# Optimization experiments

Hardware: AMD Instinct MI355X
Metric: run time of the kernel (lower is better)

## Reference

```python
"""Two-layer interleaved hybrid streaming-encoder trunk (chunk-causal, CHUNK = 64 frames).

Layer i uses token mixer (i mod 2):
  mixer 0: chunked spatial gating unit (gMLP style), 128-position blocks, 8 channel groups,
           each with its own block-causal 128x128 position-mixing matrix.
  mixer 1: multi-head latent attention (DeepSeek-V3 style) with low-rank q / kv latents and a
           decoupled rotary key shared by all heads; block-causal chunk mask, 128-query sweep.
Every layer is a Conformer macaron:
  x += 1/2 SwiGLU(RMSNorm(x)); x += mixer(RMSNorm(x)); x += 1/2 SwiGLU(RMSNorm(x))
and the trunk ends with one RMSNorm.

Inputs:  x (BATCH, SEQ, D_MODEL) float32, positions (BATCH, SEQ) int32 absolute stream positions.
Output:  (BATCH, SEQ, D_MODEL).
"""
import jax, jax.numpy as jnp
from jax import lax

D_MODEL = 2048
BATCH = 2
SEQ = 8192
DEPTH = 2

CHUNK = 64
N_MIXERS = 2
N_A_LAYERS = (DEPTH + 1) // 2
N_B_LAYERS = DEPTH // 2
EPS = 1e-6

D_FF = 5632

SGU_BLOCK = 128
SGU_WIDTH = 2 * D_MODEL
SGU_GROUPS = 8
SGU_GROUP_DIM = SGU_WIDTH // SGU_GROUPS

MLA_HEADS = 16
Q_LORA = 512
KV_LORA = 512
QK_NOPE = 128
QK_ROPE = 64
V_DIM = 128
QK_DIM = QK_NOPE + QK_ROPE
ROPE_THETA = 10000.0
Q_BLOCK = 128


def rmsnorm(x, g):
    xf = x.astype(jnp.float32)
    y = xf * lax.rsqrt(jnp.mean(xf * xf, axis=-1, keepdims=True) + EPS)
    return (y * g.astype(jnp.float32)).astype(x.dtype)


def layernorm(x, g, b):
    xf = x.astype(jnp.float32)
    mu = jnp.mean(xf, axis=-1, keepdims=True)
    var = jnp.mean(jnp.square(xf - mu), axis=-1, keepdims=True)
    y = (xf - mu) * lax.rsqrt(var + EPS)
    return (y * g.astype(jnp.float32) + b.astype(jnp.float32)).astype(x.dtype)


def swiglu(h, w_in, w_out):
    gate, up = jnp.split(h @ w_in, 2, axis=-1)
    return (jax.nn.silu(gate) * up) @ w_out


def rope(x, positions):
    half = x.shape[-1] // 2
    inv_freq = 1.0 / (ROPE_THETA ** (jnp.arange(half, dtype=jnp.float32) / half))
    ang = positions.astype(jnp.float32)[..., None] * inv_freq
    cos = jnp.cos(ang)[:, :, None, :]
    sin = jnp.sin(ang)[:, :, None, :]
    xf = x.astype(jnp.float32)
    x1, x2 = xf[..., :half], xf[..., half:]
    out = jnp.concatenate([x1 * cos - x2 * sin, x1 * sin + x2 * cos], axis=-1)
    return out.astype(x.dtype)


def sgu_mixer(h, w_in, v_gain, v_bias, w_spatial, b_spatial, w_out):
    B, S, _ = h.shape
    uv = jax.nn.gelu(h @ w_in)
    u, v = jnp.split(uv, 2, axis=-1)
    v = layernorm(v, v_gain, v_bias)
    nb = S // SGU_BLOCK
    v = v.reshape(B, nb, SGU_BLOCK, SGU_GROUPS, SGU_GROUP_DIM)
    pos_chunk = jnp.arange(SGU_BLOCK) // CHUNK
    mask = pos_chunk[:, None] >= pos_chunk[None, :]
    ws = jnp.where(mask[None], w_spatial, jnp.zeros_like(w_spatial))
    mixed = jnp.einsum('gij,bnjgc->bnigc', ws, v)
    mixed = mixed + b_spatial.T[None, None, :, :, None]
    gated = u * mixed.reshape(B, S, SGU_WIDTH)
    return gated @ w_out


def mla_mixer(h, positions, w_in, q_norm_g, w_q_up, kv_norm_g, w_kv_up, w_out):
    B, S, _ = h.shape
    proj = h @ w_in
    q_lat, kv_lat, k_rope = jnp.split(proj, [Q_LORA, Q_LORA + KV_LORA], axis=-1)
    q = (rmsnorm(q_lat, q_norm_g) @ w_q_up).reshape(B, S, MLA_HEADS, QK_DIM)
    q = jnp.concatenate([q[..., :QK_NOPE], rope(q[..., QK_NOPE:], positions)], axis=-1)
    q = q * (QK_DIM ** -0.5)
    k_rope = rope(k_rope[:, :, None, :], positions)
    kv = (rmsnorm(kv_lat, kv_norm_g) @ w_kv_up).reshape(B, S, MLA_HEADS, QK_NOPE + V_DIM)
    k_nope, v = kv[..., :QK_NOPE], kv[..., QK_NOPE:]
    k = jnp.concatenate(
        [k_nope, jnp.broadcast_to(k_rope, (B, S, MLA_HEADS, QK_ROPE))], axis=-1)

    nq = S // Q_BLOCK
    q_blocks = q.reshape(B, nq, Q_BLOCK, MLA_HEADS, QK_DIM).transpose(1, 0, 2, 3, 4)
    key_chunk = jnp.arange(S) // CHUNK

    def attend(args):
        qb, idx = args
        q_chunk = (idx * Q_BLOCK + jnp.arange(Q_BLOCK)) // CHUNK
        mask = key_chunk[None, :] <= q_chunk[:, None]
        s = jnp.einsum('bqhd,bkhd->bhqk', qb, k).astype(jnp.float32)
        s = jnp.where(mask[None, None], s, -jnp.inf)
        p = jax.nn.softmax(s, axis=-1).astype(v.dtype)
        return jnp.einsum('bhqk,bkhd->bqhd', p, v)

    o = lax.map(attend, (q_blocks, jnp.arange(nq)))
    o = o.transpose(1, 0, 2, 3, 4).reshape(B, S, MLA_HEADS * V_DIM)
    return o @ w_out


def setup_inputs(seed: int = 0) -> dict:
    key = jax.random.key(seed)
    ks = jax.random.split(key, 24)

    def nrm(k, shape, scale):
        return jax.random.normal(k, shape, jnp.float32) * scale

    def gain(k, shape):
        return 1.0 + 0.02 * jax.random.normal(k, shape, jnp.float32)

    x = jax.random.normal(ks[0], (BATCH, SEQ, D_MODEL), jnp.float32)
    offset = jax.random.randint(ks[1], (BATCH, 1), 0, 4096, dtype=jnp.int32)
    positions = offset + jnp.arange(SEQ, dtype=jnp.int32)[None, :]
    return {
        "x": x,
        "positions": positions,
        "ln_ffn1": gain(ks[2], (DEPTH, D_MODEL)),
        "ffn1_w_in": nrm(ks[3], (DEPTH, D_MODEL, 2 * D_FF), D_MODEL ** -0.5),
        "ffn1_w_out": nrm(ks[4], (DEPTH, D_FF, D_MODEL), D_FF ** -0.5),
        "ln_mix": gain(ks[5], (DEPTH, D_MODEL)),
        "ln_ffn2": gain(ks[6], (DEPTH, D_MODEL)),
        "ffn2_w_in": nrm(ks[7], (DEPTH, D_MODEL, 2 * D_FF), D_MODEL ** -0.5),
        "ffn2_w_out": nrm(ks[8], (DEPTH, D_FF, D_MODEL), D_FF ** -0.5),
        "sgu_w_in": nrm(ks[9], (N_A_LAYERS, D_MODEL, 2 * SGU_WIDTH), D_MODEL ** -0.5),
        "sgu_v_gain": gain(ks[10], (N_A_LAYERS, SGU_WIDTH)),
        "sgu_v_bias": nrm(ks[11], (N_A_LAYERS, SGU_WIDTH), 0.02),
        "sgu_w_spatial": nrm(ks[12], (N_A_LAYERS, SGU_GROUPS, SGU_BLOCK, SGU_BLOCK), SGU_BLOCK ** -0.5),
        "sgu_b_spatial": gain(ks[13], (N_A_LAYERS, SGU_GROUPS, SGU_BLOCK)),
        "sgu_w_out": nrm(ks[14], (N_A_LAYERS, SGU_WIDTH, D_MODEL), SGU_WIDTH ** -0.5),
        "mla_w_in": nrm(ks[15], (N_B_LAYERS, D_MODEL, Q_LORA + KV_LORA + QK_ROPE), D_MODEL ** -0.5),
        "mla_q_norm": gain(ks[16], (N_B_LAYERS, Q_LORA)),
        "mla_w_q_up": nrm(ks[17], (N_B_LAYERS, Q_LORA, MLA_HEADS * QK_DIM), Q_LORA ** -0.5),
        "mla_kv_norm": gain(ks[18], (N_B_LAYERS, KV_LORA)),
        "mla_w_kv_up": nrm(ks[19], (N_B_LAYERS, KV_LORA, MLA_HEADS * (QK_NOPE + V_DIM)), KV_LORA ** -0.5),
        "mla_w_out": nrm(ks[20], (N_B_LAYERS, MLA_HEADS * V_DIM, D_MODEL), (MLA_HEADS * V_DIM) ** -0.5),
        "ln_final": gain(ks[21], (D_MODEL,)),
    }


def reference(x, positions, ln_ffn1, ffn1_w_in, ffn1_w_out, ln_mix, ln_ffn2, ffn2_w_in, ffn2_w_out,
              sgu_w_in, sgu_v_gain, sgu_v_bias, sgu_w_spatial, sgu_b_spatial, sgu_w_out,
              mla_w_in, mla_q_norm, mla_w_q_up, mla_kv_norm, mla_w_kv_up, mla_w_out, ln_final):
    for i in range(DEPTH):
        x = x + 0.5 * swiglu(rmsnorm(x, ln_ffn1[i]), ffn1_w_in[i], ffn1_w_out[i])
        h = rmsnorm(x, ln_mix[i])
        j = i // N_MIXERS
        if i % N_MIXERS == 0:
            x = x + sgu_mixer(h, sgu_w_in[j], sgu_v_gain[j], sgu_v_bias[j],
                              sgu_w_spatial[j], sgu_b_spatial[j], sgu_w_out[j])
        else:
            x = x + mla_mixer(h, positions, mla_w_in[j], mla_q_norm[j], mla_w_q_up[j],
                              mla_kv_norm[j], mla_w_kv_up[j], mla_w_out[j])
        x = x + 0.5 * swiglu(rmsnorm(x, ln_ffn2[i]), ffn2_w_in[i], ffn2_w_out[i])
    return rmsnorm(x, ln_final)
```

## Files before the change

kernel.hip:

```cpp
#include <hip/hip_runtime.h>
#include <hip/hip_cooperative_groups.h>
#include <cstdio>
#include <cstdint>
namespace cg = cooperative_groups;
constexpr int NWAVES = 8, NTHR = 512;
constexpr int M = 16384, SEQ = 8192, DM = 2048, FF = 5632, SW = 4096;
constexpr int NH = 16, QKD = 192, MLA_IN = 1088, MLA_INP = 1280, QUP_N = 3072, KVUP_N = 4096;
constexpr float EPS = 1e-6f;
constexpr float C2 = 0.07216878364870322f * 1.4426950408889634f;

constexpr size_t MiB = 1u << 20;
constexpr size_t WS_ROPE = 1 * MiB;
constexpr size_t WS_RSS = 5 * MiB, RSS_SZ = 131072, WS_QSS = WS_RSS + 7 * RSS_SZ, WS_KVSS = WS_QSS + RSS_SZ, WS_VSUM = WS_KVSS + RSS_SZ, WS_VSQ = WS_VSUM + RSS_SZ, WS_STAT_END = WS_VSQ + RSS_SZ;
constexpr size_t WS_WFI = 8 * MiB, WFI_SZ = 44 * MiB, WS_WFO = 184 * MiB, WFO_SZ = 22 * MiB;
constexpr size_t WS_WSI = 272 * MiB, WS_WSO = 304 * MiB, WS_WMI = 320 * MiB, WS_WQU = 325 * MiB, WS_WKV = 328 * MiB, WS_WMO = 332 * MiB;
constexpr size_t WS_XN = 340 * MiB, WS_BIG = 404 * MiB, WS_PROJ = 660 * MiB, WS_O = 700 * MiB, WS_KR = 764 * MiB, WS_END = 766 * MiB;
constexpr int LDS_BYTES = 147456;

#define GAS __attribute__((address_space(1)))
#define KARG_U64(i) (((const volatile unsigned long long __attribute__((address_space(4)))*)__builtin_amdgcn_kernarg_segment_ptr())[(i)])
#define KARG_PTR(i) ((const void*)(const GAS void*)KARG_U64(i))
#define KARG_INT(i) (((const volatile int __attribute__((address_space(4)))*)__builtin_amdgcn_kernarg_segment_ptr())[48 + (i)])
#define IN_F(i) ((const float*)KARG_PTR(i))
#define OUT_P ((float*)KARG_PTR(22))
// ... 225 lines not shown
            if (last) E.prefetch(lds + STAGE_BYTES, cur, wr, wid, lane);
            if constexpr (SP2) {
            PG8_LDB(B0, 0, 0); PG8_LDB(B1, 0, 1); PG8_SCHED; PG8_LDA(At, 0, 0); PG8_STAGE(PG8_SA(1, 1), a1 + hstepA, voffA);
            PG8_WAIT_V(8); PG8_WAIT_L(0); PG8_BAR; PG8_MMA(0, 0, At, B0); PG8_MMA(0, 1, At, B1); PG8_BAR; PG8_SCHED;
            PG8_LDA(At, 0, 1); PG8_STAGE(PG8_SB(0, 0), b2, voffB); PG8_STAGE(PG8_SB(0, 1), b2 + hstep, voffB); PG8_STAGE(PG8_SA(0, 0), a2, voffA);
            PG8_WAIT_V(8); PG8_WAIT_L(0); PG8_BAR; PG8_MMA(1, 0, At, B0); PG8_MMA(1, 1, At, B1); PG8_BAR; PG8_SCHED;
            PG8_LDB(B0, 1, 0); PG8_LDB(B1, 1, 1); PG8_SCHED; PG8_LDA(At, 1, 0); PG8_STAGE(PG8_SA(0, 1), a2 + hstepA, voffA);
            PG8_WAIT_V(8); PG8_WAIT_L(0); PG8_BAR; PG8_MMA(0, 0, At, B0); PG8_MMA(0, 1, At, B1); PG8_BAR; PG8_SCHED;
            PG8_LDA(At, 1, 1); PG8_STAGE(PG8_SB(1, 0), b3, voffB); PG8_STAGE(PG8_SB(1, 1), b3 + hstep, voffB); PG8_STAGE(PG8_SA(1, 0), a3, voffA);
            PG8_WAIT_V(8); PG8_WAIT_L(0); PG8_BAR; PG8_MMA(1, 0, At, B0); PG8_MMA(1, 1, At, B1); PG8_BAR; PG8_SCHED;
            } else {
            PG8_LDB(B0, 0, 0); PG8_SCHED; PG8_LDA(At, 0, 0); PG8_STAGE(PG8_SA(1, 1), a1 + hstepA, voffA);
            PG8_WAIT_L(8); PG8_BAR; PG8_WAIT_L(0); PG8_MMA(0, 0, At, B0); PG8_BAR; PG8_SCHED;
            PG8_LDB(B1, 0, 1); PG8_STAGE(PG8_SB(0, 0), b2, voffB);
            PG8_BAR; PG8_WAIT_L(0); PG8_MMA(0, 1, At, B1); PG8_BAR;
            PG8_LDA(At, 0, 1); PG8_STAGE(PG8_SA(0, 0), a2, voffA);
            PG8_BAR; PG8_WAIT_L(0); PG8_MMA(1, 0, At, B0); PG8_BAR; PG8_SCHED;
            PG8_STAGE(PG8_SB(0, 1), b2 + hstep, voffB);
            PG8_WAIT_V(6); PG8_BAR; PG8_MMA(1, 1, At, B1); PG8_BAR;
            PG8_LDB(B0, 1, 0); PG8_SCHED; PG8_LDA(At, 1, 0); PG8_STAGE(PG8_SA(0, 1), a2 + hstepA, voffA);
            PG8_WAIT_L(8); PG8_BAR; PG8_WAIT_L(0); PG8_MMA(0, 0, At, B0); PG8_BAR; PG8_SCHED;
            PG8_LDB(B1, 1, 1); PG8_STAGE(PG8_SB(1, 0), b3, voffB);
            PG8_BAR; PG8_WAIT_L(0); PG8_MMA(0, 1, At, B1); PG8_BAR;
            PG8_LDA(At, 1, 1); PG8_STAGE(PG8_SA(1, 0), a3, voffA);
            PG8_BAR; PG8_WAIT_L(0); PG8_MMA(1, 0, At, B0); PG8_BAR; PG8_SCHED;
            PG8_STAGE(PG8_SB(1, 1), b3 + hstep, voffB);
            PG8_WAIT_V(6); PG8_BAR; PG8_MMA(1, 1, At, B1); PG8_BAR;
            }
        }
        if constexpr (ALIGN_EPI) { if (wr == 0) PG8_BAR; }
        if constexpr (!Epi::AFTER_DRAIN) { E(acc, cur, wr, wc, fr, fq, lds + STAGE_BYTES, wid); S.done(cur); }
        if (!has_next) break;
#pragma unroll
        for (int a = 0; a < 2; ++a)
#pragma unroll
            for (int b = 0; b < 2; ++b)
#pragma unroll
                for (int m = 0; m < 4; ++m)
#pragma unroll
                    for (int n = 0; n < 2; ++n) acc[a][b][m][n] = (f32x4){0.f, 0.f, 0.f, 0.f};
        cur = nxt; cA = nA; cB = nB; ++ui;
        if constexpr (ALIGN_EPI) { if (wr == 1) PG8_BAR; }
    }
    PG8_WAIT_V(0);
    if constexpr (!ALIGN_EPI) { if (wr == 0) PG8_BAR; }
    PG8_BAR;
    if constexpr (Epi::AFTER_DRAIN) { E.fused(acc, cur, wr, wc, fr, fq, lds, wid, lane); S.done(cur); }
#undef PG8_SA
#undef PG8_SB
#undef PG8_STAGE
#undef PG8_LDA
#undef PG8_LDB
#undef PG8_MMA
#undef PG8_WAIT_V
#undef PG8_WAIT_L
#undef PG8_BAR
#undef PG8_SCHED
}
}

#ifndef MK_PER_PHASE
#define MK_PER_PHASE 0
#endif
#define LAS __attribute__((address_space(3)))
typedef unsigned short bf16;
typedef unsigned v4u __attribute__((ext_vector_type(4)));
typedef unsigned v2u __attribute__((ext_vector_type(2)));
typedef float f32x4 __attribute__((ext_vector_type(4)));
typedef float f32x2v __attribute__((ext_vector_type(2)));
typedef short bf16x8 __attribute__((ext_vector_type(8)));
typedef short s16x4 __attribute__((ext_vector_type(4)));
typedef float f32x16 __attribute__((ext_vector_type(16)));

__device__ __forceinline__ float wave_sum(float v) {
#pragma unroll
    for (int o = 1; o < 64; o <<= 1) v += __shfl_xor(v, o);
    return v;
}
__device__ __forceinline__ unsigned pk2(float lo, float hi) { return pg8::cvt_pk_bf16(lo, hi); }
__device__ __forceinline__ float bflo(unsigned w) { return __uint_as_float(w << 16); }
__device__ __forceinline__ float bfhi(unsigned w) { return __uint_as_float(w & 0xffff0000u); }

__device__ __forceinline__ void transpose_item(const float* W, int K, int N, bf16* WT, int mode, float scale, const float* kgain, LAS float* scr, int item, int lane) {
    const int nblk = N / 32, kb = item / nblk, nb = item % nblk, k0 = 64 * kb, n0 = 32 * nb;
    int drow0 = n0;
    if (mode == 1) { const int half = (n0 >= FF) ? 1 : 0; const int j = n0 - half * FF; drow0 = (j >> 7) * 256 + half * 128 + (j & 127); }
    float v[32];
    const float* src = W + (size_t)(k0 + (lane >> 5)) * N + n0 + (lane & 31);
#pragma unroll
    for (int i = 0; i < 32; ++i) v[i] = __builtin_nontemporal_load(src + (size_t)(2 * i) * N);
#pragma unroll
    for (int i = 0; i < 32; ++i) scr[(2 * i + (lane >> 5)) * 33 + (lane & 31)] = v[i];
    asm volatile("s_waitcnt lgkmcnt(0)" ::: "memory");
    const int c = lane & 7;
    f32x4 g0 = (f32x4){scale, scale, scale, scale}, g1 = g0;
    if (kgain) { g0 = *(const f32x4*)(kgain + k0 + 8 * c) * scale; g1 = *(const f32x4*)(kgain + k0 + 8 * c + 4) * scale; }
#pragma unroll
    for (int j = 0; j < 4; ++j) { const int n = (lane >> 3) + 8 * j; const LAS float* s = scr + (8 * c) * 33 + n;
        v4u o; o.x = pk2(s[0 * 33] * g0.x, s[1 * 33] * g0.y); o.y = pk2(s[2 * 33] * g0.z, s[3 * 33] * g0.w); o.z = pk2(s[4 * 33] * g1.x, s[5 * 33] * g1.y); o.w = pk2(s[6 * 33] * g1.z, s[7 * 33] * g1.w);
        *(v4u*)(WT + (size_t)(drow0 + n) * K + k0 + 8 * c) = o; }
    asm volatile("s_waitcnt lgkmcnt(0)" ::: "memory");
}
__device__ __forceinline__ void transpose_matrix(const float* W, int K, int N, bf16* WT, int mode, float scale, const float* kgain, LAS float* scr, int gw, int NGW, int lane) {
    const int items = (K / 64) * (N / 32);
    for (int it = gw; it < items; it += NGW) transpose_item(W, K, N, WT, mode, scale, kgain, scr, it, lane);
}

__device__ __forceinline__ void row_bf16_ss(const float* xrow, bf16* orow, u64_t* ss_out, int lane) {
    const f32x4* xr = (const f32x4*)xrow + lane;
    f32x4 v[8]; float s = 0.f;
#pragma unroll
    for (int j = 0; j < 8; ++j) { v[j] = xr[64 * j]; s += (v[j].x * v[j].x + v[j].y * v[j].y) + (v[j].z * v[j].z + v[j].w * v[j].w); }
    s = wave_sum(s);
    v2u* o8 = (v2u*)orow + lane;
#pragma unroll
    for (int j = 0; j < 8; ++j) { v2u o; o.x = pk2(v[j].x, v[j].y); o.y = pk2(v[j].z, v[j].w); o8[64 * j] = o; }
    if (lane == 0) *ss_out = (u64_t)__float2ll_rn(s * 16777216.0f);
}
__device__ __forceinline__ void rms_row_out(const bf16* xrow, const float* g, float ss, float* orow, int lane) {
    const float rstd = 1.0f / sqrtf(ss * (1.f / DM) + EPS);
    const v4u* xr = (const v4u*)xrow + lane; const f32x4* gr = (const f32x4*)g + 2 * lane; f32x4* o = (f32x4*)orow + 2 * lane;
    v4u w[4];
#pragma unroll
    for (int j = 0; j < 4; ++j) w[j] = xr[64 * j];
#pragma unroll
    for (int j = 0; j < 4; ++j) { const f32x4 g0 = gr[128 * j], g1 = gr[128 * j + 1];
        o[128 * j] = (f32x4){bflo(w[j].x) * rstd * g0.x, bfhi(w[j].x) * rstd * g0.y, bflo(w[j].y) * rstd * g0.z, bfhi(w[j].y) * rstd * g0.w};
        o[128 * j + 1] = (f32x4){bflo(w[j].z) * rstd * g1.x, bfhi(w[j].z) * rstd * g1.y, bflo(w[j].w) * rstd * g1.z, bfhi(w[j].w) * rstd * g1.w}; }
}

__device__ __forceinline__ void sgu_spatial_phase(LAS unsigned char* lds, const bf16* U, bf16* GO, const bf16* V, const u64_t* vsum, const u64_t* vsq, const float* gain, const float* bias, const float* wsp, const float* bsp, int G, int bx) {
    constexpr int P = 272, VTB = 128 * P;
    LAS unsigned char* WsL = lds; LAS float* GB = (LAS float*)(lds + 3 * VTB);
    int tid_ = threadIdx.x; asm volatile("" : "+v"(tid_));
    const int tid = tid_, lane = tid & 63, fr = lane & 15, fq = lane >> 4; const int wid = __builtin_amdgcn_readfirstlane(tid >> 6);
    const int cc = tid & 15, jp = tid >> 4;
    const int nunits = bx < 1024 ? (1024 - bx + G - 1) / G : 0, nch = 4 * nunits;
    const int i0 = wid * 16; const int nks = (i0 < 64) ? 2 : 4;
    v4u vr[2][4], ur[2][4]; f32x2v sr[2][4];
    int cur_g = -1; float bsv = 0.f;
#define SP_COORD(t) const int u_ = bx + ((t) >> 2) * G, g_ = u_ & 7, nb_ = u_ >> 3, chunk_ = (t) & 3; const size_t row0_ = (size_t)nb_ * 128; const int cbase_ = g_ * 512 + chunk_ * 128;
#define SP_LOAD(slot, t) do { SP_COORD(t) \
        _Pragma("unroll") for (int hs_ = 0; hs_ < 4; ++hs_) { const size_t r_ = row0_ + 64 * (hs_ >> 1) + 2 * jp + (hs_ & 1); vr[slot][hs_] = *(const v4u*)(V + r_ * SW + cbase_ + cc * 8); { const float mu_ = stat_get(vsum[r_]) * (1.f / SW); sr[slot][hs_] = (f32x2v){mu_, 1.0f / sqrtf(fmaxf(stat_get(vsq[r_]) * (1.f / SW) - mu_ * mu_, 0.f) + EPS)}; } } \
        _Pragma("unroll") for (int c4_ = 0; c4_ < 4; ++c4_) ur[slot][c4_] = *(const v4u*)(U + (row0_ + i0 + fr) * SW + cbase_ + c4_ * 32 + 8 * fq); } while (0)
#define SP_STEP(slot, t, buf) do { SP_COORD(t) \
        if (chunk_ == 0 && g_ != cur_g) { __syncthreads(); \
            _Pragma("unroll") for (int i_ = 0; i_ < 8; ++i_) { const int e4 = tid + 512 * i_; f32x4 w = *(const f32x4*)(wsp + (size_t)g_ * 16384 + (size_t)e4 * 4); const int row = e4 >> 5, j = (e4 & 31) * 4; \
                if ((row >> 6) < (j >> 6)) w = (f32x4){0.f, 0.f, 0.f, 0.f}; \
                *(LAS v2u*)(WsL + row * P + j * 2) = (v2u){pk2(w.x, w.y), pk2(w.z, w.w)}; } \
            GB[tid] = gain[g_ * 512 + tid]; GB[512 + tid] = bias[g_ * 512 + tid]; bsv = bsp[g_ * 128 + i0 + fr]; cur_g = g_; __syncthreads(); } \
        LAS unsigned char* VTb = lds + (1 + (buf)) * VTB; \
        { const int lc = chunk_ * 128 + cc * 8; \
          const f32x4 ga0 = *(const LAS f32x4*)(GB + lc), ga1 = *(const LAS f32x4*)(GB + lc + 4), bi0 = *(const LAS f32x4*)(GB + 512 + lc), bi1 = *(const LAS f32x4*)(GB + 512 + lc + 4); \
          _Pragma("unroll") for (int half = 0; half < 2; ++half) { const int j = 64 * half + 2 * jp; const v4u w0 = vr[slot][2 * half], w1 = vr[slot][2 * half + 1]; const f32x2v s0 = sr[slot][2 * half], s1 = sr[slot][2 * half + 1]; \
              const int cofs = (((j >> 3) ^ cc) << 4) + (j & 7) * 2; \
              _Pragma("unroll") for (int e = 0; e < 4; ++e) { const float gA = e < 2 ? ga0[2 * e] : ga1[2 * e - 4], gB = e < 2 ? ga0[2 * e + 1] : ga1[2 * e - 3], bA = e < 2 ? bi0[2 * e] : bi1[2 * e - 4], bB = e < 2 ? bi0[2 * e + 1] : bi1[2 * e - 3]; \
                  const float y0a = (bflo(w0[e]) - s0.x) * s0.y * gA + bA, y1a = (bflo(w1[e]) - s1.x) * s1.y * gA + bA; \
                  const float y0b = (bfhi(w0[e]) - s0.x) * s0.y * gB + bB, y1b = (bfhi(w1[e]) - s1.x) * s1.y * gB + bB; \
                  *(LAS unsigned*)(VTb + (cc * 8 + 2 * e) * P + cofs) = pk2(y0a, y1a); \
                  *(LAS unsigned*)(VTb + (cc * 8 + 2 * e + 1) * P + cofs) = pk2(y0b, y1b); } } } \
        __syncthreads(); \
        bf16x8 wf[4]; \
        _Pragma("unroll") for (int ks = 0; ks < 4; ++ks) wf[ks] = *(const LAS bf16x8*)(WsL + (i0 + fr) * P + (32 * ks + 8 * fq) * 2); \
        _Pragma("unroll") for (int c4 = 0; c4 < 4; ++c4) { \
            f32x4 acc[2]; \
            _Pragma("unroll") for (int n = 0; n < 2; ++n) { acc[n] = (f32x4){0.f, 0.f, 0.f, 0.f}; const int vrow = c4 * 32 + 8 * (fr >> 2) + 4 * n + (fr & 3); const int sw = (vrow >> 3) & 15; \
                _Pragma("unroll") for (int ks = 0; ks < 4; ++ks) if (ks < nks) { const bf16x8 vf = *(const LAS bf16x8*)(VTb + vrow * P + (((4 * ks + fq) ^ sw) << 4)); acc[n] = __builtin_amdgcn_mfma_f32_16x16x32_bf16(vf, wf[ks], acc[n], 0, 0, 0); } } \
            bf16* up = GO + (row0_ + i0 + fr) * SW + cbase_ + c4 * 32 + 8 * fq; \
            const v4u uw = ur[slot][c4]; v4u o; \
            o.x = pk2(bflo(uw.x) * (acc[0][0] + bsv), bfhi(uw.x) * (acc[0][1] + bsv)); o.y = pk2(bflo(uw.y) * (acc[0][2] + bsv), bfhi(uw.y) * (acc[0][3] + bsv)); \
            o.z = pk2(bflo(uw.z) * (acc[1][0] + bsv), bfhi(uw.z) * (acc[1][1] + bsv)); o.w = pk2(bflo(uw.w) * (acc[1][2] + bsv), bfhi(uw.w) * (acc[1][3] + bsv)); \
            *(v4u*)up = o; } \
        if ((t) + 2 < nch) SP_LOAD(slot, (t) + 2); } while (0)
    if (nch > 0) { SP_LOAD(0, 0); SP_LOAD(1, 1); }
    for (int t = 0; t < nch; t += 2) { SP_STEP(0, t, 0); SP_STEP(1, t + 1, 1); }
    __syncthreads();
#undef SP_COORD
#undef SP_LOAD
#undef SP_STEP
}

__device__ __forceinline__ int crow(int r, int hi) { return (r & 3) + 8 * (r >> 2) + 4 * hi; }
__device__ __forceinline__ float att_max3(float a, float b, float c) { float r; asm("v_max3_f32 %0, %1, %2, %3" : "=v"(r) : "v"(a), "v"(b), "v"(c)); return r; }
__device__ __forceinline__ float att_max2(float a, float b) { float r; asm("v_max_f32_e32 %0, %1, %2" : "=v"(r) : "v"(a), "v"(b)); return r; }
__device__ __forceinline__ void attn_unit(int b, int h, int qb, const bf16* Q, const bf16* KV, const bf16* KR, const f32x2v* tab, bf16* O, LAS unsigned char* lds) {
    constexpr int KP = 400, KBUF = 64 * KP, VBUF = 16384, VOFF = 2 * KBUF, WSF_OFF = VOFF + 3 * VBUF;
    int tid_ = threadIdx.x; asm volatile("" : "+v"(tid_));
// ... 125 lines not shown
    bf16* Ow = O + (rowbase + q0 + wid * 32) * DM + h * 128 + r32;
#pragma unroll
    for (int r = 0; r < 16; ++r) { const int orow = crow(r, hi); const float rl = __builtin_amdgcn_rcpf(wsf[32 + orow]);
#pragma unroll
        for (int c = 0; c < 4; c += 1) { const unsigned w = pk2(o[c][r] * rl, 0.f); Ow[(size_t)orow * DM + 32 * c] = (bf16)(w & 0xffffu); } }
#undef ATT_DMA
}
__device__ __forceinline__ void attn_phase(LAS unsigned char* lds, const bf16* Q, const bf16* KV, const bf16* KR, const f32x2v* tab, bf16* O, int G, int bx) {
    for (int i = 0;; ++i) { const int idx = i * G + bx; if (idx >= 1024) break;
        const int i4 = idx >> 8, v0 = idx & 255, v = (v0 & 7) * 32 + (v0 >> 3), bh = v >> 3, s = v & 7;
        const int qb = i4 == 0 ? 31 - s : i4 == 1 ? 16 + s : i4 == 2 ? 15 - s : s;
        attn_unit(bh >> 4, bh & 15, qb, Q, KV, KR, tab, O, lds); }
}

typedef GAS unsigned gu32;
#define XB_TMO      128
#define XB_XCNT(j)  (256  + 64 * (j))
#define XB_XSUB(j)  (1280 + 64 * (j))
#define XB_XGEN(j)  (2304 + 64 * (j))
#define XB_TOP      3328
#define XB_TOPGEN   3392
#define XCD_BAR_WORDS 3456
#define XB_SPIN_CAP (1u << 18)

__device__ __forceinline__ unsigned xb_ld(unsigned* p)              { return __hip_atomic_load(p, __ATOMIC_RELAXED, __HIP_MEMORY_SCOPE_AGENT); }
__device__ __forceinline__ unsigned xb_add(unsigned* p, unsigned v) { return __hip_atomic_fetch_add(p, v, __ATOMIC_RELAXED, __HIP_MEMORY_SCOPE_AGENT); }
__device__ __forceinline__ unsigned xb_xcc_id() { return (unsigned)__builtin_amdgcn_s_getreg((3 << 11) | 20) & 0xFu; }
#define XB_SPIN(cond, bar) do { unsigned _sp = 0; while (cond) { __builtin_amdgcn_s_sleep(1); \
    if ((++_sp & 255u) == 0u) { if (xb_ld(&(bar)[XB_TMO])) break; if (_sp > XB_SPIN_CAP) { atomicAdd(&(bar)[XB_TMO], 1u); break; } } } } while (0)

struct XcdBarrier {
    unsigned* bar; unsigned x;
    volatile LAS unsigned* st;
};

__device__ __forceinline__ XcdBarrier xcd_barrier_post(unsigned* bar, volatile LAS unsigned* st) {
    XcdBarrier b; b.bar = bar; b.x = xb_xcc_id(); b.st = st;
    if (threadIdx.x == 0) (void)xb_add(&bar[XB_XCNT(b.x)], 1u);
    return b;
}
__device__ __forceinline__ void xcd_barrier_complete(unsigned* bar, unsigned x, unsigned& nloc, unsigned& nx) {
    const unsigned G = gridDim.x * gridDim.y * gridDim.z;
    unsigned sum, cnt, mine, sp = 0u;
    for (;;) {
        sum = 0u; cnt = 0u; mine = 0u;
#pragma unroll
        for (unsigned j = 0; j < 16; ++j) { const unsigned c = xb_ld(&bar[XB_XCNT(j)]); sum += c; cnt += (c > 0u) ? 1u : 0u; mine = (j == x) ? c : mine; }
        if (sum == G) break;
        __builtin_amdgcn_s_sleep(1);
        if ((++sp & 255u) == 0u) { if (xb_ld(&bar[XB_TMO])) break; if (sp > XB_SPIN_CAP) { atomicAdd(&bar[XB_TMO], 1u); break; } }
    }
    nloc = mine > 0u ? mine : 1u; nx = cnt > 0u ? cnt : 1u;
}

__device__ __forceinline__ void xcd_barrier(const XcdBarrier& b) {
    asm volatile("s_waitcnt vmcnt(0)" ::: "memory");
    __syncthreads();
    if (threadIdx.x == 0) {
        unsigned* bar = b.bar;
        __builtin_amdgcn_s_waitcnt(0);
        unsigned nloc = b.st[0], nx = b.st[1];
        if (nloc == 0u) { xcd_barrier_complete(bar, b.x, nloc, nx); b.st[0] = nloc; b.st[1] = nx; }
        const unsigned old = xb_add(&bar[XB_XSUB(b.x)], 1u);
        const unsigned gen = old / nloc;
        if (old + 1u == (gen + 1u) * nloc) {
            __builtin_amdgcn_fence(__ATOMIC_RELEASE, "agent");
            asm volatile("s_waitcnt vmcnt(0)" ::: "memory");
            const unsigned og = xb_add(&bar[XB_TOP], 1u);
            const unsigned tg = og / nx;
            if (og + 1u == (tg + 1u) * nx) xb_add(&bar[XB_TOPGEN], 1u);
            else XB_SPIN(xb_ld(&bar[XB_TOPGEN]) == tg, bar);
            __builtin_amdgcn_fence(__ATOMIC_ACQUIRE, "agent");
            xb_add(&bar[XB_XGEN(b.x)], 1u);
            asm volatile("s_waitcnt vmcnt(0)" ::: "memory");
        } else {
            XB_SPIN(xb_ld(&bar[XB_XGEN(b.x)]) == gen, bar);
            __builtin_amdgcn_fence(__ATOMIC_ACQUIRE, "agent");
            asm volatile("s_waitcnt vmcnt(0)" ::: "memory");
        }
    }
    __syncthreads();
}

struct Args { const void* in[22]; float* out; unsigned char* ws; int ph_lo, ph_hi, coop, pad; };
constexpr int NPHASES = 17;

__global__ void __launch_bounds__(NTHR, 2) mk_fwd(Args a) {
    extern __shared__ __attribute__((aligned(16))) unsigned char lds_raw[];
    LAS unsigned char* lds = (LAS unsigned char*)lds_raw;
    cg::grid_group grid = cg::this_grid();
    const int G = gridDim.x;
#define NGW (G * NWAVES)
    const int ph_lo = KARG_INT(0), ph_hi = KARG_INT(1), coop = KARG_INT(2);
    int ph = 0;
#ifndef DUP_MASK
#define DUP_MASK 0u
#endif
    volatile LAS unsigned* bar_st = (volatile LAS unsigned*)(lds + 147456 - 64);
    if (threadIdx.x < 2) bar_st[threadIdx.x] = 0u;
    __syncthreads();
    XcdBarrier xbar; xbar.bar = (unsigned*)WS_P; xbar.x = 0; xbar.st = bar_st;
    bool bar_ready = false;
#define BEGIN_PHASE if (ph_lo <= ph && ph < ph_hi) { for (int rep_ = 0; rep_ < ((((unsigned)DUP_MASK >> ph) & 1u) ? 2 : 1); ++rep_) { unsigned char* ws = WS_P; float* out = OUT_P; bf16* XN = (bf16*)(ws + WS_XN); bf16* BIG = (bf16*)(ws + WS_BIG); f32x2v* TAB = (f32x2v*)(ws + WS_ROPE); int tid_ = threadIdx.x, bx_ = blockIdx.x; asm volatile("" : "+v"(tid_), "+s"(bx_)); const int tid = tid_, bx = bx_, lane = tid & 63, wave = __builtin_amdgcn_readfirstlane(tid >> 6), gw = bx * NWAVES + wave; (void)bx; (void)out; (void)XN; (void)BIG; (void)TAB; (void)lane; (void)tid; (void)wave; (void)gw;
#define END_PHASE } if (coop && ph + 1 < ph_hi) { if (!bar_ready) { grid.sync(); xbar = xcd_barrier_post((unsigned*)WS_P, bar_st); bar_ready = true; } else { xbar.bar = (unsigned*)WS_P; xcd_barrier(xbar); } } } ++ph;

    BEGIN_PHASE
        if (bx == 0) for (int i = tid; i < XCD_BAR_WORDS; i += NTHR) ((unsigned*)ws)[i] = 0u;
        { v4u* z = (v4u*)(ws + WS_RSS + RSS_SZ); const int nz = (int)((WS_STAT_END - WS_RSS - RSS_SZ) / 16);
          for (int i = bx * NTHR + tid; i < nz; i += G * NTHR) z[i] = (v4u){0u, 0u, 0u, 0u}; }
        { const float* x_in = IN_F(0); u64_t* rss0 = (u64_t*)(ws + WS_RSS);
          for (int m = gw; m < M; m += NGW) row_bf16_ss(x_in + (size_t)m * DM, XN + (size_t)m * DM, rss0 + m, lane); }
        LAS float* scr = (LAS float*)(lds + wave * 16384);
        for (int i = 0; i < 2; ++i) for (int w = 0; w < 2; ++w) {
            transpose_matrix((w ? IN_F(7) : IN_F(3)) + (size_t)i * DM * 2 * FF, DM, 2 * FF, (bf16*)(ws + WS_WFI + (size_t)(2 * i + w) * WFI_SZ), 1, 1.f, (w ? IN_F(6) : IN_F(2)) + i * DM, scr, gw, NGW, lane);
            transpose_matrix((w ? IN_F(8) : IN_F(4)) + (size_t)i * FF * DM, FF, DM, (bf16*)(ws + WS_WFO + (size_t)(2 * i + w) * WFO_SZ), 0, 1.f, nullptr, scr, gw, NGW, lane);
        }
        transpose_matrix(IN_F(9), DM, 2 * SW, (bf16*)(ws + WS_WSI), 0, 1.f, IN_F(5), scr, gw, NGW, lane);
        transpose_matrix(IN_F(14), SW, DM, (bf16*)(ws + WS_WSO), 0, 1.f, nullptr, scr, gw, NGW, lane);
        transpose_matrix(IN_F(15), DM, MLA_IN, (bf16*)(ws + WS_WMI), 0, 1.f, IN_F(5) + DM, scr, gw, NGW, lane);
        transpose_matrix(IN_F(17), 512, QUP_N, (bf16*)(ws + WS_WQU), 0, C2, IN_F(16), scr, gw, NGW, lane);
        transpose_matrix(IN_F(19), 512, KVUP_N, (bf16*)(ws + WS_WKV), 0, 1.f, IN_F(18), scr, gw, NGW, lane);
        transpose_matrix(IN_F(20), DM, DM, (bf16*)(ws + WS_WMO), 0, 1.f, nullptr, scr, gw, NGW, lane);
        { v4u* padp = (v4u*)(ws + WS_WMI + (size_t)MLA_IN * DM * 2); const int npad = (MLA_INP - MLA_IN) * DM * 2 / 16;
          for (int i = bx * NTHR + tid; i < npad; i += G * NTHR) padp[i] = (v4u){0u, 0u, 0u, 0u}; }
        for (int idx = bx * NTHR + tid; idx < M * 32; idx += G * NTHR) { const int m = idx >> 5, f = idx & 31;
            const float inv = __builtin_amdgcn_exp2f(-(float)f * (13.287712379549449f / 32.f)); const float ang = (float)((const int*)KARG_PTR(1))[m] * inv;
            double rev = (double)ang * 0.15915494309189535; rev -= __builtin_rint(rev); const float fr = (float)rev;
            TAB[idx] = (f32x2v){__builtin_amdgcn_cosf(fr), __builtin_amdgcn_sinf(fr)}; }
    END_PHASE

#pragma nounroll
    for (int f = 0; f < 4; ++f) {
        const int layer = f >> 1;
        const int ni = f + (f > 0 ? 1 : 0) + (f > 2 ? 1 : 0);
        BEGIN_PHASE
            pg8::Gemm gm{XN, (const bf16*)(ws + WS_WFI + (size_t)f * WFI_SZ), M, 2 * FF, DM, DM}; pg8::StaticOrder S; S.init(M, 2 * FF, G, bx);
            pg8::EpiSwiglu E{(unsigned)WS_BIG, FF, (unsigned)(WS_RSS + (size_t)ni * RSS_SZ), 1.f / DM};
#ifndef DIS_G0
            pg8::gemm_phase<pg8::EpiSwiglu, pg8::StaticOrder, true, true>(lds, gm, S, E);
#endif
        END_PHASE
        BEGIN_PHASE
            pg8::Gemm gm{BIG, (const bf16*)(ws + WS_WFO + (size_t)f * WFO_SZ), M, DM, FF, FF}; pg8::StaticOrder S; S.init(M, DM, G, bx);
            pg8::EpiResid E{f == 0 ? 1 : 0, 0.5f, (unsigned)(WS_RSS + (size_t)(ni + 1) * RSS_SZ)};
#ifndef DIS_G1
            pg8::gemm_phase<pg8::EpiResid, pg8::StaticOrder, true, true>(lds, gm, S, E);
#endif
        END_PHASE
        if ((f & 1) == 0) {
            const int mi = 1 + 3 * layer;
            if (layer == 0) {
                BEGIN_PHASE
                    pg8::Gemm gm{XN, (const bf16*)(ws + WS_WSI), M, 2 * SW, DM, DM}; pg8::StaticOrder S; S.init(M, 2 * SW, G, bx);
                    pg8::EpiBf16<1, 1> E{(unsigned)WS_BIG, SW, SW, (unsigned)((size_t)M * SW), (unsigned)(WS_RSS + (size_t)mi * RSS_SZ), 1.f / DM, (unsigned)WS_VSUM, (unsigned)WS_VSQ};
#ifndef DIS_G2
                    pg8::gemm_phase<pg8::EpiBf16<1, 1>, pg8::StaticOrder, true, true>(lds, gm, S, E);
#endif
                END_PHASE
                BEGIN_PHASE
#ifndef DIS_SGU
                    sgu_spatial_phase(lds, BIG, BIG + (size_t)M * SW, BIG + (size_t)M * SW, (const u64_t*)(ws + WS_VSUM), (const u64_t*)(ws + WS_VSQ), IN_F(10), IN_F(11), IN_F(12), IN_F(13), G, bx);
#endif
                END_PHASE
            } else {
#define PROJ ((bf16*)(ws + WS_PROJ))
#define KR ((bf16*)(ws + WS_KR))
#define Qb BIG
#define KVb (BIG + (size_t)M * QUP_N)
#define Ob ((bf16*)(ws + WS_O))
                BEGIN_PHASE
                    pg8::Gemm gm{XN, (const bf16*)(ws + WS_WMI), M, 1024, DM, DM}; pg8::StaticOrder S; S.init(M, 1024, G, bx);
                    pg8::EpiBf16<0, 2> E{(unsigned)WS_PROJ, MLA_INP, 0, 0u, (unsigned)(WS_RSS + (size_t)mi * RSS_SZ), 1.f / DM, (unsigned)WS_QSS, (unsigned)WS_KVSS};
#ifndef DIS_G3
                    pg8::gemm_phase<pg8::EpiBf16<0, 2>, pg8::StaticOrder, true, true>(lds, gm, S, E);
#endif
                    { pg8::Gemm gs{XN, (const bf16*)(ws + WS_WMI) + (size_t)1024 * DM, M, 1024, 512, DM, DM, 1024u, 1024u}; pg8::StaticOrder S2; S2.init(M, 1024, G, bx);
                      pg8::EpiPartial E2{(unsigned)WS_O};
                      pg8::gemm_phase<pg8::EpiPartial, pg8::StaticOrder, true, true>(lds, gs, S2, E2); }
                END_PHASE
                BEGIN_PHASE
                    for (int m = gw; m < M; m += NGW) if (lane < 32) { const float* part = (const float*)(ws + WS_O) + (size_t)m * 64;
                        const float rs = __builtin_amdgcn_rsqf(stat_get(((const u64_t*)(ws + WS_RSS + (size_t)mi * RSS_SZ))[m]) * (1.f / DM) + EPS);
                        const float x1 = ((part[lane] + part[(size_t)M * 64 + lane]) + (part[(size_t)2 * M * 64 + lane] + part[(size_t)3 * M * 64 + lane])) * rs;
                        const float x2 = ((part[32 + lane] + part[(size_t)M * 64 + 32 + lane]) + (part[(size_t)2 * M * 64 + 32 + lane] + part[(size_t)3 * M * 64 + 32 + lane])) * rs;
                        const f32x2v cs = TAB[(size_t)m * 32 + lane]; const unsigned w = pk2(x1 * cs.x - x2 * cs.y, x1 * cs.y + x2 * cs.x);
                        KR[(size_t)m * 64 + lane] = (bf16)(w & 0xffffu); KR[(size_t)m * 64 + 32 + lane] = (bf16)(w >> 16); }
                    { pg8::Gemm gm{PROJ, (const bf16*)(ws + WS_WQU), M, QUP_N, 512, MLA_INP}; pg8::StaticOrder S; S.init(M, QUP_N, G, bx);
                      pg8::EpiBf16<0, 0> E{(unsigned)WS_BIG, QUP_N, 0, 0u, (unsigned)WS_QSS, 1.f / 512, 0u, 0u};
#ifndef DIS_G4
                      pg8::gemm_phase<pg8::EpiBf16<0, 0>, pg8::StaticOrder, true, true>(lds, gm, S, E);
#endif
                    }
                    { pg8::Gemm gm{PROJ + 512, (const bf16*)(ws + WS_WKV), M, KVUP_N, 512, MLA_INP}; pg8::StaticOrder S; S.init(M, KVUP_N, G, bx);
                      pg8::EpiBf16<0, 0> E{(unsigned)(WS_BIG + (size_t)M * QUP_N * 2), KVUP_N, 0, 0u, (unsigned)WS_KVSS, 1.f / 512, 0u, 0u};
#ifndef DIS_G5
// ... 53 lines not shown
```

Before: 6.050 ms.

## Widen weight transpose tiles and use per-group barriers at selected phase seams

```diff
diff --git a/kernel.hip b/kernel.hip
--- a/kernel.hip
+++ b/kernel.hip
@@ -331,27 +331,27 @@
 __device__ __forceinline__ float bfhi(unsigned w) { return __uint_as_float(w & 0xffff0000u); }
 
 __device__ __forceinline__ void transpose_item(const float* W, int K, int N, bf16* WT, int mode, float scale, const float* kgain, LAS float* scr, int item, int lane) {
-    const int nblk = N / 32, kb = item / nblk, nb = item % nblk, k0 = 64 * kb, n0 = 32 * nb;
+    const int nblk = N / 64, kb = item / nblk, nb = item % nblk, k0 = 64 * kb, n0 = 64 * nb;
     int drow0 = n0;
     if (mode == 1) { const int half = (n0 >= FF) ? 1 : 0; const int j = n0 - half * FF; drow0 = (j >> 7) * 256 + half * 128 + (j & 127); }
-    float v[32];
-    const float* src = W + (size_t)(k0 + (lane >> 5)) * N + n0 + (lane & 31);
-#pragma unroll
-    for (int i = 0; i < 32; ++i) v[i] = __builtin_nontemporal_load(src + (size_t)(2 * i) * N);
-#pragma unroll
-    for (int i = 0; i < 32; ++i) scr[(2 * i + (lane >> 5)) * 33 + (lane & 31)] = v[i];
+    f32x2v v[32];
+    const float* src = W + (size_t)(k0 + (lane >> 5)) * N + n0 + 2 * (lane & 31);
+#pragma unroll
+    for (int i = 0; i < 32; ++i) v[i] = __builtin_nontemporal_load((const f32x2v*)(src + (size_t)(2 * i) * N));
+#pragma unroll
+    for (int i = 0; i < 32; ++i) { LAS float* d = scr + (2 * i + (lane >> 5)) * 65 + 2 * (lane & 31); d[0] = v[i].x; d[1] = v[i].y; }
     asm volatile("s_waitcnt lgkmcnt(0)" ::: "memory");
     const int c = lane & 7;
     f32x4 g0 = (f32x4){scale, scale, scale, scale}, g1 = g0;
     if (kgain) { g0 = *(const f32x4*)(kgain + k0 + 8 * c) * scale; g1 = *(const f32x4*)(kgain + k0 + 8 * c + 4) * scale; }
 #pragma unroll
-    for (int j = 0; j < 4; ++j) { const int n = (lane >> 3) + 8 * j; const LAS float* s = scr + (8 * c) * 33 + n;
-        v4u o; o.x = pk2(s[0 * 33] * g0.x, s[1 * 33] * g0.y); o.y = pk2(s[2 * 33] * g0.z, s[3 * 33] * g0.w); o.z = pk2(s[4 * 33] * g1.x, s[5 * 33] * g1.y); o.w = pk2(s[6 * 33] * g1.z, s[7 * 33] * g1.w);
+    for (int j = 0; j < 8; ++j) { const int n = (lane >> 3) + 8 * j; const LAS float* s = scr + (8 * c) * 65 + n;
+        v4u o; o.x = pk2(s[0 * 65] * g0.x, s[1 * 65] * g0.y); o.y = pk2(s[2 * 65] * g0.z, s[3 * 65] * g0.w); o.z = pk2(s[4 * 65] * g1.x, s[5 * 65] * g1.y); o.w = pk2(s[6 * 65] * g1.z, s[7 * 65] * g1.w);
         *(v4u*)(WT + (size_t)(drow0 + n) * K + k0 + 8 * c) = o; }
     asm volatile("s_waitcnt lgkmcnt(0)" ::: "memory");
 }
 __device__ __forceinline__ void transpose_matrix(const float* W, int K, int N, bf16* WT, int mode, float scale, const float* kgain, LAS float* scr, int gw, int NGW, int lane) {
-    const int items = (K / 64) * (N / 32);
+    const int items = (K / 64) * (N / 64);
     for (int it = gw; it < items; it += NGW) transpose_item(W, K, N, WT, mode, scale, kgain, scr, it, lane);
 }
 
@@ -643,6 +643,26 @@
     __syncthreads();
 }
 
+#define GRP_BAR_WORD0 3584
+__device__ __forceinline__ void grp_barrier(unsigned* words, int grp, unsigned nblk) {
+    asm volatile("s_waitcnt vmcnt(0)" ::: "memory");
+    __syncthreads();
+    if (threadIdx.x == 0) {
+        __builtin_amdgcn_fence(__ATOMIC_RELEASE, "agent");
+        asm volatile("s_waitcnt vmcnt(0)" ::: "memory");
+        unsigned* c = words + GRP_BAR_WORD0 + 64 * grp;
+        const unsigned old = xb_add(c, 1u), target = (old / nblk + 1u) * nblk;
+        unsigned sp = 0u;
+        while (xb_ld(c) < target) { __builtin_amdgcn_s_sleep(1); if (++sp > (1u << 22)) break; }
+        __builtin_amdgcn_fence(__ATOMIC_ACQUIRE, "agent");
+        asm volatile("s_waitcnt vmcnt(0)" ::: "memory");
+    }
+    __syncthreads();
+}
+#ifndef GRP_SEAM_MASK
+#define GRP_SEAM_MASK ((1u << 1) | (1u << 6) | (1u << 7) | (1u << 8) | (1u << 9) | (1u << 13) | (1u << 14))
+#endif
+
 struct Args { const void* in[22]; float* out; unsigned char* ws; int ph_lo, ph_hi, coop, pad; };
 constexpr int NPHASES = 17;
 
@@ -663,15 +683,15 @@
     XcdBarrier xbar; xbar.bar = (unsigned*)WS_P; xbar.x = 0; xbar.st = bar_st;
     bool bar_ready = false;
 #define BEGIN_PHASE if (ph_lo <= ph && ph < ph_hi) { for (int rep_ = 0; rep_ < ((((unsigned)DUP_MASK >> ph) & 1u) ? 2 : 1); ++rep_) { unsigned char* ws = WS_P; float* out = OUT_P; bf16* XN = (bf16*)(ws + WS_XN); bf16* BIG = (bf16*)(ws + WS_BIG); f32x2v* TAB = (f32x2v*)(ws + WS_ROPE); int tid_ = threadIdx.x, bx_ = blockIdx.x; asm volatile("" : "+v"(tid_), "+s"(bx_)); const int tid = tid_, bx = bx_, lane = tid & 63, wave = __builtin_amdgcn_readfirstlane(tid >> 6), gw = bx * NWAVES + wave; (void)bx; (void)out; (void)XN; (void)BIG; (void)TAB; (void)lane; (void)tid; (void)wave; (void)gw;
-#define END_PHASE } if (coop && ph + 1 < ph_hi) { if (!bar_ready) { grid.sync(); xbar = xcd_barrier_post((unsigned*)WS_P, bar_st); bar_ready = true; } else { xbar.bar = (unsigned*)WS_P; xcd_barrier(xbar); } } } ++ph;
+#define END_PHASE } if (coop && ph + 1 < ph_hi) { if (!bar_ready) { grid.sync(); xbar = xcd_barrier_post((unsigned*)WS_P, bar_st); bar_ready = true; } else if (((unsigned)GRP_SEAM_MASK >> ph) & 1u & (unsigned)((G & 7) == 0)) { grp_barrier((unsigned*)WS_P, (int)(blockIdx.x & 7), (unsigned)G >> 3); } else { xbar.bar = (unsigned*)WS_P; xcd_barrier(xbar); } } } ++ph;
 
     BEGIN_PHASE
-        if (bx == 0) for (int i = tid; i < XCD_BAR_WORDS; i += NTHR) ((unsigned*)ws)[i] = 0u;
+        if (bx == 0) for (int i = tid; i < 4096; i += NTHR) ((unsigned*)ws)[i] = 0u;
         { v4u* z = (v4u*)(ws + WS_RSS + RSS_SZ); const int nz = (int)((WS_STAT_END - WS_RSS - RSS_SZ) / 16);
           for (int i = bx * NTHR + tid; i < nz; i += G * NTHR) z[i] = (v4u){0u, 0u, 0u, 0u}; }
         { const float* x_in = IN_F(0); u64_t* rss0 = (u64_t*)(ws + WS_RSS);
           for (int m = gw; m < M; m += NGW) row_bf16_ss(x_in + (size_t)m * DM, XN + (size_t)m * DM, rss0 + m, lane); }
-        LAS float* scr = (LAS float*)(lds + wave * 16384);
+        LAS float* scr = (LAS float*)(lds + wave * 16640);
         for (int i = 0; i < 2; ++i) for (int w = 0; w < 2; ++w) {
             transpose_matrix((w ? IN_F(7) : IN_F(3)) + (size_t)i * DM * 2 * FF, DM, 2 * FF, (bf16*)(ws + WS_WFI + (size_t)(2 * i + w) * WFI_SZ), 1, 1.f, (w ? IN_F(6) : IN_F(2)) + i * DM, scr, gw, NGW, lane);
             transpose_matrix((w ? IN_F(8) : IN_F(4)) + (size_t)i * FF * DM, FF, DM, (bf16*)(ws + WS_WFO + (size_t)(2 * i + w) * WFO_SZ), 0, 1.f, nullptr, scr, gw, NGW, lane);
```

Measured after the change: 6.022 ms. About the same (-0.5%).
